# Optimization experiments

Hardware: AMD Instinct MI355X
Metric: run time of the kernel (lower is better)

## Reference

```python
import jax
import jax.numpy as jnp
from jax import lax
import numpy as np

D_MODEL = 2048
BATCH = 1
SEQ = 8192
DEPTH = 2

PLE_DIM = 256
RMS_EPS = 1e-6

MLSTM_HEADS = 4
MLSTM_HEAD_DIM = 256
MLSTM_W = MLSTM_HEADS * MLSTM_HEAD_DIM
MLSTM_CONV = 4
MLSTM_CHUNK = 64
GATE_SOFTCAP = 15.0

RWKV_HEADS = 8
RWKV_HEAD_DIM = 64
RWKV_W = RWKV_HEADS * RWKV_HEAD_DIM
DECAY_LORA = 96
AAA_LORA = 96
GATE_LORA = 256
RWKV_GN_EPS = 64e-5

S5_GROUP = 16
S5_GROUPS = 32
S5_W = S5_GROUP * S5_GROUPS
S5_STATE = 64

FFN_HIDDEN = ((8 * D_MODEL + 3 * 256 - 1) // (3 * 256)) * 256

M_IN = 4 * MLSTM_W + 2 * MLSTM_HEADS
RWKV_IN = 3 * RWKV_W + DECAY_LORA + AAA_LORA + GATE_LORA
N_BRANCH = 3
N_IN = M_IN + RWKV_IN + S5_W + N_BRANCH * D_MODEL
IN_SPLIT = (M_IN, M_IN + RWKV_IN, M_IN + RWKV_IN + S5_W)
RWKV_SPLIT = (RWKV_W, 2 * RWKV_W, 3 * RWKV_W, 3 * RWKV_W + DECAY_LORA, 3 * RWKV_W + DECAY_LORA + AAA_LORA)


def _rmsnorm(x, g):
    xf = x.astype(jnp.float32)
    y = xf * lax.rsqrt(jnp.mean(xf * xf, axis=-1, keepdims=True) + RMS_EPS)
    return (y * g.astype(jnp.float32)).astype(x.dtype)


def _shift(x, n):
    return jnp.pad(x, ((0, 0), (n, 0), (0, 0)))[:, :x.shape[1]]


def _causal_dwconv(x, w):
    out = x * w[0]
    for j in range(1, w.shape[0]):
        out = out + w[j] * _shift(x, j)
    return out


def _token_shift(x, mu):
    return x + (_shift(x, 1) - x) * mu


def _softcap(z):
    return GATE_SOFTCAP * jnp.tanh(z / GATE_SOFTCAP)


def _mlstm(q, k, v, o, ig, fg, norm_g):
    B, T, _ = q.shape
    H, dh, L = MLSTM_HEADS, MLSTM_HEAD_DIM, MLSTM_CHUNK
    nc = T // L
    f32 = jnp.float32

    def to_chunks(z):
        return z.astype(f32).reshape(B, nc, L, H, dh).transpose(1, 0, 3, 2, 4)

    def gate_chunks(z):
        return z.reshape(B, nc, L, H).transpose(1, 0, 3, 2)

    qc = to_chunks(q) * (dh ** -0.5)
    kc = to_chunks(k)
    vc = to_chunks(v)
    ic = gate_chunks(_softcap(ig.astype(f32)))
    logf = jax.nn.log_sigmoid(_softcap(fg.astype(f32)))
    bc = jnp.cumsum(gate_chunks(logf), axis=-1)
    causal = jnp.tril(jnp.ones((L, L), dtype=bool))

    def step(carry, inp):
        C, n, m = carry
        qb, kb, vb, ib, bb = inp
        dmat = bb[..., :, None] - bb[..., None, :] + ib[..., None, :]
        dmat = jnp.where(causal, dmat, -jnp.inf)
        inter = bb + m[..., None]
        m_t = jnp.maximum(inter, jnp.max(dmat, axis=-1))
        s = jnp.einsum('bhtd,bhsd->bhts', qb, kb) * jnp.exp(dmat - m_t[..., None])
        inter_w = jnp.exp(inter - m_t)
        num = jnp.einsum('bhts,bhsd->bhtd', s, vb) + inter_w[..., None] * jnp.einsum('bhtk,bhvk->bhtv', qb, C)
        den = jnp.sum(s, axis=-1) + inter_w * jnp.einsum('bhtk,bhk->bht', qb, n)
        h = num / jnp.maximum(jnp.abs(den), jnp.exp(-m_t))[..., None]
        b_end = bb[..., -1]
        wlog = b_end[..., None] - bb + ib
        m_new = jnp.maximum(b_end + m, jnp.max(wlog, axis=-1))
        decay = jnp.exp(b_end + m - m_new)
        ws = jnp.exp(wlog - m_new[..., None])
        C_new = decay[..., None, None] * C + jnp.einsum('bhs,bhsv,bhsk->bhvk', ws, vb, kb)
        n_new = decay[..., None] * n + jnp.einsum('bhs,bhsk->bhk', ws, kb)
        return (C_new, n_new, m_new), h

    carry0 = (jnp.zeros((B, H, dh, dh), f32), jnp.zeros((B, H, dh), f32), jnp.zeros((B, H), f32))
    _, h = lax.scan(step, carry0, (qc, kc, vc, ic, bc))
    h = h.transpose(1, 0, 3, 2, 4).reshape(B, T, H, dh)
    h = h * lax.rsqrt(jnp.mean(h * h, axis=-1, keepdims=True) + RMS_EPS)
    h = h.reshape(B, T, MLSTM_W) * norm_g.astype(f32)
    return jax.nn.sigmoid(o.astype(f32)) * h


def _rwkv7(r, k, v, wl, al, gl, w0, w2, a0, a2, g2, k_k, k_a, r_k, ln_g, ln_b):
    B, T, _ = r.shape
    H, dh = RWKV_HEADS, RWKV_HEAD_DIM
    f32 = jnp.float32
    r, k, v = r.astype(f32), k.astype(f32), v.astype(f32)
    w = -jax.nn.softplus(-(w0 + jnp.tanh(wl.astype(f32)) @ w2)) - 0.5
    decay = jnp.exp(-jnp.exp(w))
    a = jax.nn.sigmoid(a0 + al.astype(f32) @ a2)
    g = jax.nn.sigmoid(gl.astype(f32)) @ g2
    kk = (k * k_k).reshape(B, T, H, dh)
    kk = kk / jnp.maximum(jnp.sqrt(jnp.sum(kk * kk, axis=-1, keepdims=True)), 1e-12)
    k = k * (1.0 + (a - 1.0) * k_a)

    def heads(z):
        return z.reshape(B, T, H, dh).transpose(1, 0, 2, 3)

    kk_t = kk.transpose(1, 0, 2, 3)

    def step(S, inp):
        r_t, w_t, k_t, v_t, kk_s, a_t = inp
        sa = jnp.einsum('bhvk,bhk->bhv', S, -kk_s)
        S = (S * w_t[:, :, None, :] + sa[..., None] * (kk_s * a_t)[:, :, None, :]
             + v_t[..., None] * k_t[:, :, None, :])
        return S, jnp.einsum('bhvk,bhk->bhv', S, r_t)

    S0 = jnp.zeros((B, H, dh, dh), f32)
    _, y = lax.scan(step, S0, (heads(r), heads(decay), heads(k), heads(v), kk_t, heads(a)))
    y = y.transpose(1, 0, 2, 3)
    mu = jnp.mean(y, axis=-1, keepdims=True)
    var = jnp.mean((y - mu) ** 2, axis=-1, keepdims=True)
    y = ((y - mu) * lax.rsqrt(var + RWKV_GN_EPS)).reshape(B, T, RWKV_W) * ln_g + ln_b
    bonus = jnp.sum((r * k * r_k).reshape(B, T, H, dh), axis=-1, keepdims=True) * v.reshape(B, T, H, dh)
    y = y + bonus.reshape(B, T, RWKV_W)
    return y * g


def _s5(u, a_re, a_im, log_dt, b_re, b_im, c_re, c_im, d, glu_w, glu_b):
    B, T, _ = u.shape
    G, P = S5_GROUPS, S5_GROUP
    uf = u.astype(jnp.float32).reshape(B, T, G, P)
    dt = jnp.exp(log_dt)[:, None]
    mag = jnp.exp(a_re * dt)
    ang = a_im * dt
    abar_re, abar_im = mag * jnp.cos(ang), mag * jnp.sin(ang)
    den = a_re * a_re + a_im * a_im
    nr, ni = abar_re - 1.0, abar_im
    coef_re = (nr * a_re + ni * a_im) / den
    coef_im = (ni * a_re - nr * a_im) / den
    bu_re = jnp.einsum('btgp,gnp->btgn', uf, b_re)
    bu_im = jnp.einsum('btgp,gnp->btgn', uf, b_im)
    x_re = coef_re * bu_re - coef_im * bu_im
    x_im = coef_re * bu_im + coef_im * bu_re
    ar = jnp.broadcast_to(abar_re, x_re.shape)
    ai = jnp.broadcast_to(abar_im, x_re.shape)

    def combine(e1, e2):
        a1r, a1i, b1r, b1i = e1
        a2r, a2i, b2r, b2i = e2
        return (a2r * a1r - a2i * a1i, a2r * a1i + a2i * a1r,
                a2r * b1r - a2i * b1i + b2r, a2r * b1i + a2i * b1r + b2i)

    _, _, s_re, s_im = lax.associative_scan(combine, (ar, ai, x_re, x_im), axis=1)
    y = (jnp.einsum('btgn,gpn->btgp', s_re, c_re) - jnp.einsum('btgn,gpn->btgp', s_im, c_im)
         + d.reshape(G, P) * uf)
    y = jax.nn.gelu(y.reshape(B, T, S5_W))
    return y * jax.nn.sigmoid(y @ glu_w + glu_b)


def setup_inputs(seed: int = 0) -> dict:
    key = jax.random.key(seed)
    ks = iter(jax.random.split(key, 48))
    L = DEPTH
    f32 = jnp.float32

    def nrm(shape, fan_in, scale=1.0):
        return jax.random.normal(next(ks), shape, f32) * (scale * fan_in ** -0.5)

    def gain(shape, center=1.0):
        return center + 0.02 * jax.random.normal(next(ks), shape, f32)

    def unif(shape, lo, hi):
        return jax.random.uniform(next(ks), shape, f32, minval=lo, maxval=hi)

    inputs = {
        'x': jax.random.normal(next(ks), (BATCH, SEQ, D_MODEL), f32),
        'p': jax.random.normal(next(ks), (DEPTH, BATCH, SEQ, PLE_DIM), f32),
        'norm_mix_g': gain((L, D_MODEL)),
        'w_in': nrm((L, D_MODEL, N_IN), D_MODEL),
        'mlstm_conv': nrm((L, MLSTM_CONV, 2 * MLSTM_W), MLSTM_CONV),
        'mlstm_ib': -2.0 + 0.5 * jax.random.normal(next(ks), (L, MLSTM_HEADS), f32),
        'mlstm_fb': unif((L, MLSTM_HEADS), 3.0, 6.0),
        'mlstm_norm_g': gain((L, MLSTM_W)),
        'rwkv_mu': unif((L, RWKV_IN), 0.0, 1.0),
        'rwkv_w0': unif((L, RWKV_W), -6.0, -1.0),
        'rwkv_w2': nrm((L, DECAY_LORA, RWKV_W), DECAY_LORA, 0.1),
        'rwkv_a0': 0.1 * jax.random.normal(next(ks), (L, RWKV_W), f32),
        'rwkv_a2': nrm((L, AAA_LORA, RWKV_W), AAA_LORA, 0.1),
        'rwkv_g2': nrm((L, GATE_LORA, RWKV_W), GATE_LORA),
        'rwkv_kk': gain((L, RWKV_W), 0.85),
        'rwkv_ka': gain((L, RWKV_W)),
        'rwkv_rk': 0.1 * jax.random.normal(next(ks), (L, RWKV_W), f32),
        'rwkv_ln_g': gain((L, RWKV_W)),
        'rwkv_ln_b': 0.01 * jax.random.normal(next(ks), (L, RWKV_W), f32),
        's5_a_re': -0.5 + 0.01 * jax.random.normal(next(ks), (L, S5_GROUPS, S5_STATE), f32),
        's5_a_im': (jnp.pi * jnp.arange(S5_STATE, dtype=f32)
                    + 0.01 * jax.random.normal(next(ks), (L, S5_GROUPS, S5_STATE), f32)),
        's5_log_dt': unif((L, S5_GROUPS), float(np.log(1e-3)), float(np.log(1e-1))),
        's5_b_re': nrm((L, S5_GROUPS, S5_STATE, S5_GROUP), 2 * S5_GROUP),
        's5_b_im': nrm((L, S5_GROUPS, S5_STATE, S5_GROUP), 2 * S5_GROUP),
        's5_c_re': nrm((L, S5_GROUPS, S5_GROUP, S5_STATE), 2 * S5_STATE),
        's5_c_im': nrm((L, S5_GROUPS, S5_GROUP, S5_STATE), 2 * S5_STATE),
        's5_d': jax.random.normal(next(ks), (L, S5_W), f32),
        's5_glu_w': nrm((L, S5_W, S5_W), S5_W),
        's5_glu_b': 0.01 * jax.random.normal(next(ks), (L, S5_W), f32),
        'w_up_m': nrm((L, MLSTM_W, D_MODEL), MLSTM_W),
        'w_up_r': nrm((L, RWKV_W, D_MODEL), RWKV_W),
        'w_up_s': nrm((L, S5_W, D_MODEL), S5_W),
        'w_out': nrm((L, D_MODEL, D_MODEL), D_MODEL),
        'norm_ffn_g': gain((L, D_MODEL)),
        'ffn_w_gate': nrm((L, D_MODEL, FFN_HIDDEN), D_MODEL),
        'ffn_w_up': nrm((L, D_MODEL, FFN_HIDDEN), D_MODEL),
        'ffn_w_down': nrm((L, FFN_HIDDEN, D_MODEL), FFN_HIDDEN),
        'norm_ple_g': gain((L, D_MODEL)),
        'ple_w_gate': nrm((L, D_MODEL, D_MODEL), D_MODEL),
        'ple_w_proj': nrm((L, PLE_DIM, D_MODEL), PLE_DIM),
        'final_norm_g': gain((D_MODEL,)),
    }
    return inputs


def reference(x, p, norm_mix_g, w_in, mlstm_conv, mlstm_ib, mlstm_fb, mlstm_norm_g,
              rwkv_mu, rwkv_w0, rwkv_w2, rwkv_a0, rwkv_a2, rwkv_g2, rwkv_kk, rwkv_ka, rwkv_rk,
              rwkv_ln_g, rwkv_ln_b, s5_a_re, s5_a_im, s5_log_dt, s5_b_re, s5_b_im, s5_c_re,
              s5_c_im, s5_d, s5_glu_w, s5_glu_b, w_up_m, w_up_r, w_up_s, w_out, norm_ffn_g,
              ffn_w_gate, ffn_w_up, ffn_w_down, norm_ple_g, ple_w_gate, ple_w_proj, final_norm_g):
    h = x
    dt = x.dtype
    for i in range(DEPTH):
        xn = _rmsnorm(h, norm_mix_g[i])
# ... rest of the reference not shown
```

## Files before the change

### kernel.hip

```cpp
#include <hip/hip_runtime.h>
#include <hip/hip_cooperative_groups.h>
#include <cstdio>
#include <cstdint>
namespace cg = cooperative_groups;

#define LAS __attribute__((address_space(3)))
typedef unsigned short bh;
typedef short bf16x8 __attribute__((ext_vector_type(8)));
typedef float f32x4 __attribute__((ext_vector_type(4)));
typedef float f32x16 __attribute__((ext_vector_type(16)));
typedef unsigned u32x4 __attribute__((ext_vector_type(4)));
typedef unsigned u32x2 __attribute__((ext_vector_type(2)));

#ifndef PROBE_RW
#define PROBE_RW 1
#define PROBE_ML 1
#endif
#ifndef PROBE_REP_Q
#define PROBE_REP_Q (-1)
#endif
#ifndef SINGLE_LAUNCH
#define SINGLE_LAUNCH 1
#endif

// ... 10 lines not shown
constexpr size_t OFF_WGU = OFF_WO + SZ_SQ;
constexpr size_t OFF_WD = OFF_WGU + SZ_WGU;
constexpr size_t OFF_WPG = OFF_WD + SZ_WD;
constexpr size_t OFF_WPP = OFF_WPG + SZ_SQ;
constexpr size_t OFF_WGLU = OFF_WPP + (size_t)D * 256 * 2;
constexpr size_t OFF_WW2 = OFF_WGLU + (size_t)512 * 512 * 2;
constexpr size_t OFF_WA2 = OFF_WW2 + (size_t)512 * 256 * 2;
constexpr size_t OFF_WG2 = OFF_WA2 + (size_t)512 * 256 * 2;
constexpr size_t OFF_PBF = OFF_WG2 + (size_t)512 * 256 * 2;
constexpr size_t OFF_ABF = OFF_PBF + (size_t)2 * T * 256 * 2;
constexpr size_t OFF_YCAT = OFF_ABF + (size_t)T * D * 2;
constexpr size_t OFF_ZF = OFF_YCAT + (size_t)T * D * 2;
constexpr size_t OFF_ACT = OFF_ZF;
constexpr size_t OFF_MIX32 = OFF_ZF + (size_t)100663296;
constexpr size_t OFF_ZG = OFF_ZF + (size_t)T * ZF_LD * 4;
constexpr size_t SZ_R = (size_t)T * 512 * 4;
constexpr size_t OFF_RR = OFF_ZG + (size_t)T * NGATE * 2;
constexpr size_t OFF_RK = OFF_RR + SZ_R, OFF_RV = OFF_RK + SZ_R, OFF_RKK = OFF_RV + SZ_R, OFF_RW = OFF_RKK + SZ_R, OFF_RB = OFF_RW + SZ_R, OFF_RG = OFF_RB + SZ_R, OFF_RY = OFF_RG + SZ_R;
constexpr size_t OFF_LAW = OFF_RY + SZ_R;
constexpr size_t OFF_LAA = OFF_LAW + (size_t)T * 256 * 2, OFF_LAG = OFF_LAA + (size_t)T * 256 * 2;
constexpr size_t SZ_MB = (size_t)T * 1024 * 2;
constexpr size_t OFF_MQ = OFF_LAG + (size_t)T * 256 * 2, OFF_MK = OFF_MQ + SZ_MB, OFF_MKT = OFF_MK + SZ_MB, OFF_MVT = OFF_MKT + SZ_MB;
constexpr size_t OFF_MI = OFF_MVT + SZ_MB;
constexpr size_t OFF_MBB = OFF_MI + (size_t)4 * T * 4;
constexpr size_t OFF_MBEND = OFF_MBB + (size_t)4 * T * 4;
constexpr size_t OFF_MLOC = OFF_MBEND + 2048, OFF_MSTART = OFF_MLOC + 2048;
constexpr size_t OFF_DN = OFF_MSTART + 2048;
constexpr size_t OFF_NST = OFF_DN + (size_t)4 * NCH * 256 * 4;
constexpr size_t OFF_SEND = OFF_NST + (size_t)4 * NCH * 256 * 4;
constexpr size_t OFF_YS = OFF_SEND + (size_t)32 * NCH * 64 * 8;
constexpr size_t OFF_RZ = OFF_YS + (size_t)T * 512 * 2;
constexpr size_t OFF_RSEND = OFF_RZ + SZ_R;
constexpr size_t OFF_RPEND = OFF_RSEND + (size_t)8 * 4 * 4096 * 4;
constexpr size_t OFF_MINTER2 = OFF_RPEND + (size_t)8 * 4 * 4096 * 4;
constexpr size_t OFF_BAR = OFF_MINTER2;
constexpr size_t WS_TOTAL = OFF_MINTER2 + (size_t)T * 1024 * 4;

struct Params { const float* in[41]; float* out; unsigned char* ws; };
#define KARG4 __attribute__((address_space(4)))
__device__ __forceinline__ const float* karg_in(int i) { const KARG4 char* ka = (const KARG4 char*)__builtin_amdgcn_kernarg_segment_ptr(); return *(const float* const volatile KARG4*)(ka + (size_t)i * 8); }
#define P_IN(i) karg_in(i)
#define P_OUT ((float*)karg_in(41))
#define P_WS ((unsigned char*)karg_in(42))

__device__ __forceinline__ int TIDX() { int t = threadIdx.x; asm volatile("" : "+v"(t)); return t; }
__device__ __forceinline__ int BIDX() { int t = blockIdx.x; asm volatile("" : "+s"(t)); return t; }
__device__ __forceinline__ int GDIM() { int t = gridDim.x; asm volatile("" : "+s"(t)); return t; }
__device__ __forceinline__ bh f2bf(float f) { unsigned u = __float_as_uint(f); u += 0x7fffu + ((u >> 16) & 1u); return (bh)(u >> 16); }
__device__ __forceinline__ float bf2f(bh h) { return __uint_as_float(((unsigned)h) << 16); }
__device__ __forceinline__ unsigned pk2(float lo, float hi) { return (unsigned)f2bf(lo) | ((unsigned)f2bf(hi) << 16); }
__device__ __forceinline__ float sigmoidf_(float x) { return 1.0f / (1.0f + __expf(-x)); }
__device__ __forceinline__ float bperm_f(int srclane, float v) { return __builtin_bit_cast(float, __builtin_amdgcn_ds_bpermute(srclane << 2, __builtin_bit_cast(int, v))); }
template <int CTRL> __device__ __forceinline__ float dpp_f(float x) {
    return __builtin_bit_cast(float, __builtin_amdgcn_update_dpp(0, __builtin_bit_cast(int, x), CTRL, 0xf, 0xf, true));
}
__device__ __forceinline__ float allreduce16(float x) {
    x += dpp_f<0xB1>(x); x += dpp_f<0x4E>(x); x += dpp_f<0x141>(x); x += dpp_f<0x140>(x);
    return x;
}
__device__ __forceinline__ float rl_f(float v, int l) { return __builtin_bit_cast(float, __builtin_amdgcn_readlane(__builtin_bit_cast(int, v), l)); }
__device__ __forceinline__ float wave_sum(float v) {
    v = allreduce16(v);
    return (rl_f(v, 0) + rl_f(v, 16)) + (rl_f(v, 32) + rl_f(v, 48));
}
__device__ __forceinline__ float wave_max(float v) {
    v = fmaxf(v, dpp_f<0xB1>(v)); v = fmaxf(v, dpp_f<0x4E>(v)); v = fmaxf(v, dpp_f<0x141>(v)); v = fmaxf(v, dpp_f<0x140>(v));
    return fmaxf(fmaxf(rl_f(v, 0), rl_f(v, 16)), fmaxf(rl_f(v, 32), rl_f(v, 48)));
}
__device__ __forceinline__ float OZ() { float z = 0.f; asm volatile("" : "+v"(z)); return z; }
#define MFMA16(a, b, c) __builtin_amdgcn_mfma_f32_16x16x32_bf16(a, b, c, 0, 0, 0)
#define MFMA32(a, b, c) __builtin_amdgcn_mfma_f32_32x32x16_bf16(a, b, c, 0, 0, 0)

namespace pg8 {
constexpr int BM = 256, BK = 64, HALF = 128, HTB = HALF * BK * 2, STAGE_BYTES = 8 * HTB, NXCD = 8, WGM = 8;
__device__ __forceinline__ int lds_byte(int r, int c) { const int st = (r >> 4) * 2 + (c >> 5), rr = r & 15, cc = c & 31, ob = rr * 64 + cc * 2; return st * 1024 + (ob ^ (((ob >> 9) & 1) << 5)); }
__device__ __forceinline__ void stage_rc(int b, int& R, int& C) { const int st = b / 1024, sb = b % 1024, swz = sb ^ (((sb >> 9) & 1) << 5); R = (st >> 1) * 16 + swz / 64; C = (st & 1) * 32 + (swz % 64) / 2; }
__device__ __forceinline__ int perm32(int rho) { const int n = rho >> 4, i = rho & 15; return 8 * (i >> 2) + 4 * n + (i & 3); }
struct Unit { int pm, pn; };
struct Gemm { const bh* A; const bh* Bt; int M, N, K, lda, ldb, epi, perm, L; };
struct StaticOrder {
    int nM, nN, nwg, G, c;
    __device__ void init(int M, int N, int G_, int c_) { nM = M / BM; nN = N / BM; nwg = nM * nN; G = G_; c = c_; }
    __device__ bool next(int i, Unit& u) const {
        const long L = (long)i * G + c; if (L >= nwg) return false;
        int wgid = (int)L; { const int q = nwg / NXCD, r = nwg % NXCD, xcd = wgid % NXCD, off = wgid / NXCD; wgid = (xcd < r ? xcd * (q + 1) : r * (q + 1) + (xcd - r) * q) + off; }
        const int nig = WGM * nN, gid = wgid / nig, fm = gid * WGM, gsz = (nM - fm) < WGM ? (nM - fm) : WGM;
        u.pm = fm + ((wgid % nig) % gsz); u.pn = (wgid % nig) / gsz; return true;
    }
};
__device__ __forceinline__ unsigned cvt_pk_bf16(float lo, float hi) { unsigned r; asm volatile("v_cvt_pk_bf16_f32 %0, %1, %2" : "=v"(r) : "v"(lo), "v"(hi)); return r; }

__device__ __forceinline__ void epi_run(const Gemm& g, const f32x4 (&acc)[2][2][4][2], const Unit& u, int wr, int wc, int fr, int fq);
__device__ __forceinline__ void up_rescale(f32x4 (&acc)[2][2][4][2], const Unit& u, int wr, int wc, int fr, int fq, int goff) {
    const bh* zg = (const bh*)(P_WS + OFF_ZG) + goff;
    asm volatile("" : "+v"(fr), "+v"(fq));
    const bh* zrow0 = zg + (size_t)(u.pm * 256 + wr * 64 + fr) * NGATE + u.pn * 256 + wc * 32 + 4 * fq;
#pragma unroll
    for (int ai = 0; ai < 2; ++ai)
#pragma unroll
        for (int mp = 0; mp < 2; ++mp) {
            u32x2 gp[8], gn[8];
#pragma unroll
            for (int mm = 0; mm < 2; ++mm) { const bh* zr = zrow0 + (size_t)(ai * 128 + (mp * 2 + mm) * 16) * NGATE;
#pragma unroll
                for (int bj = 0; bj < 2; ++bj)
#pragma unroll
                    for (int n = 0; n < 2; ++n) { gp[mm * 4 + bj * 2 + n] = *(const u32x2*)(zr + bj * 128 + n * 16); gn[mm * 4 + bj * 2 + n] = *(const u32x2*)(zr + 2048 + bj * 128 + n * 16); } }
            __builtin_amdgcn_sched_barrier(0);
#pragma unroll
            for (int mm = 0; mm < 2; ++mm)
#pragma unroll
                for (int bj = 0; bj < 2; ++bj)
#pragma unroll
                    for (int n = 0; n < 2; ++n) { const u32x2 p = gp[mm * 4 + bj * 2 + n], q = gn[mm * 4 + bj * 2 + n];
                        f32x4 r;
                        r[0] = __uint_as_float(p.x << 16) * __builtin_amdgcn_rcpf(__uint_as_float(q.x << 16)); r[1] = __uint_as_float(p.x & 0xffff0000u) * __builtin_amdgcn_rcpf(__uint_as_float(q.x & 0xffff0000u));
                        r[2] = __uint_as_float(p.y << 16) * __builtin_amdgcn_rcpf(__uint_as_float(q.y << 16)); r[3] = __uint_as_float(p.y & 0xffff0000u) * __builtin_amdgcn_rcpf(__uint_as_float(q.y & 0xffff0000u));
                        acc[ai][bj][mp * 2 + mm][n] *= r; }
            __builtin_amdgcn_sched_barrier(0); }
}
__device__ __forceinline__ void gemm_phase(LAS unsigned char* lds, const Gemm& g, const StaticOrder& S) {
    const int tid = TIDX(), wid = __builtin_amdgcn_readfirstlane(tid >> 6), lane = tid & 63, wr = wid >> 2, wc = wid & 3, fr = lane & 15, fq = lane >> 4;
    const int K = g.K, nt = K / BK;
    unsigned voffA[2], voffB[2];
#pragma unroll
    for (int i = 0; i < 2; ++i) { int R, C; stage_rc(tid * 16 + i * 8192, R, C); const int Rb = g.perm ? ((R & ~31) + perm32(R & 31)) : R;
        voffA[i] = (unsigned)(R * g.lda + C) * 2u; voffB[i] = (unsigned)(Rb * g.ldb + C) * 2u; }
    const size_t kstep = (size_t)(BK * 2);
    const size_t hstepA = (size_t)HALF * g.lda * 2, hstepB = (size_t)HALF * g.ldb * 2;
    const size_t tstepA = 2 * hstepA, tstepB = 2 * hstepB;
    const unsigned ldsw = (unsigned)wid * 1024u;
    const int aoff = lds_byte(wr * 64 + fr, fq * 8), boff = lds_byte(wc * 32 + fr, fq * 8);
#define PG8_SA(b, h) (((b) * 2 + (h)) * HTB)
#define PG8_SB(b, h) ((4 + (b) * 2 + (h)) * HTB)
#define PG8_STAGE(bufoff, gbase, voff) do { _Pragma("unroll") for (int _i = 0; _i < 2; ++_i) \
        __builtin_amdgcn_global_load_lds((const unsigned*)((const char*)(gbase) + (voff)[_i]), (LAS unsigned*)(lds + (bufoff) + ldsw + _i * 8192), 16, 0, 0); } while (0)
#define PG8_LDA(dst, b, h) do { _Pragma("unroll") for (int m = 0; m < 4; ++m) _Pragma("unroll") for (int k = 0; k < 2; ++k) dst[m][k] = *(const LAS bf16x8*)(lds + PG8_SA(b, h) + aoff + m * 2048 + k * 1024); } while (0)
#define PG8_LDB(dst, b, h) do { _Pragma("unroll") for (int n = 0; n < 2; ++n) _Pragma("unroll") for (int k = 0; k < 2; ++k) dst[n][k] = *(const LAS bf16x8*)(lds + PG8_SB(b, h) + boff + n * 2048 + k * 1024); } while (0)
#define PG8_MMA(ai, bj, At, Bt) do { __builtin_amdgcn_s_setprio(1); _Pragma("unroll") for (int m = 0; m < 4; ++m) _Pragma("unroll") for (int n = 0; n < 2; ++n) _Pragma("unroll") for (int k = 0; k < 2; ++k) \
        acc[ai][bj][m][n] = __builtin_amdgcn_mfma_f32_16x16x32_bf16(Bt[n][k], At[m][k], acc[ai][bj][m][n], 0, 0, 0); __builtin_amdgcn_s_setprio(0); } while (0)
#define PG8_WAIT_V(n) asm volatile("s_waitcnt vmcnt(" #n ")" ::: "memory")
#define PG8_WAIT_L(n) asm volatile("s_waitcnt lgkmcnt(" #n ")" ::: "memory")
#define PG8_BAR __builtin_amdgcn_s_barrier()
#define PG8_SCHED __builtin_amdgcn_sched_barrier(0)
    Unit cur, nxt; int ui = 0;
    if (!S.next(0, cur)) return;
    f32x4 acc[2][2][4][2];
    { const float z = OZ();
#pragma unroll
    for (int a = 0; a < 2; ++a)
#pragma unroll
        for (int b = 0; b < 2; ++b)
#pragma unroll
            for (int m = 0; m < 4; ++m)
#pragma unroll
                for (int n = 0; n < 2; ++n) acc[a][b][m][n] = (f32x4){z, z, z, z}; }
    bf16x8 At[4][2], B0[2][2], B1[2][2];
    const char* cA = (const char*)g.A + (size_t)cur.pm * tstepA; const char* cB = (const char*)g.Bt + (size_t)cur.pn * tstepB;
    PG8_STAGE(PG8_SB(0, 0), cB, voffB); PG8_STAGE(PG8_SA(0, 0), cA, voffA); PG8_STAGE(PG8_SB(0, 1), cB + hstepB, voffB); PG8_STAGE(PG8_SA(0, 1), cA + hstepA, voffA);
    if (wr == 1) PG8_BAR;
    PG8_WAIT_V(4); PG8_BAR;
    PG8_STAGE(PG8_SB(1, 0), cB + kstep, voffB); PG8_STAGE(PG8_SA(1, 0), cA + kstep, voffA); PG8_STAGE(PG8_SB(1, 1), cB + hstepB + kstep, voffB);
    PG8_WAIT_V(6); PG8_BAR;
    for (;;) {
        const bool has_next = S.next(ui + 1, nxt);
        const char* nA = has_next ? (const char*)g.A + (size_t)nxt.pm * tstepA : cA; const char* nB = has_next ? (const char*)g.Bt + (size_t)nxt.pn * tstepB : cB;
        for (int t = 0; t < nt; t += 2) {
            if (g.epi == 11 && (t == 16 || t == 24)) up_rescale(acc, cur, wr, wc, fr, fq, t == 16 ? 0 : 2048);
            const bool last = (t == nt - 2);
            const char* a1 = cA + (size_t)(t + 1) * kstep;
            const char* a2 = last ? nA : cA + (size_t)(t + 2) * kstep; const char* b2 = last ? nB : cB + (size_t)(t + 2) * kstep;
            const char* a3 = a2 + kstep; const char* b3 = b2 + kstep;
            PG8_LDB(B0, 0, 0); PG8_SCHED; PG8_LDA(At, 0, 0); PG8_STAGE(PG8_SA(1, 1), a1 + hstepA, voffA);
            PG8_WAIT_L(8); PG8_BAR; PG8_WAIT_L(0); PG8_MMA(0, 0, At, B0); PG8_BAR; PG8_SCHED;
            PG8_LDB(B1, 0, 1); PG8_STAGE(PG8_SB(0, 0), b2, voffB);
            PG8_BAR; PG8_WAIT_L(0); PG8_MMA(0, 1, At, B1); PG8_BAR;
            PG8_LDA(At, 0, 1); PG8_STAGE(PG8_SA(0, 0), a2, voffA);
            PG8_BAR; PG8_WAIT_L(0); PG8_MMA(1, 0, At, B0); PG8_BAR; PG8_SCHED;
            PG8_STAGE(PG8_SB(0, 1), b2 + hstepB, voffB);
            PG8_WAIT_V(6); PG8_BAR; PG8_MMA(1, 1, At, B1); PG8_BAR;
            PG8_LDB(B0, 1, 0); PG8_SCHED; PG8_LDA(At, 1, 0); PG8_STAGE(PG8_SA(0, 1), a2 + hstepA, voffA);
            PG8_WAIT_L(8); PG8_BAR; PG8_WAIT_L(0); PG8_MMA(0, 0, At, B0); PG8_BAR; PG8_SCHED;
            PG8_LDB(B1, 1, 1); PG8_STAGE(PG8_SB(1, 0), b3, voffB);
            PG8_BAR; PG8_WAIT_L(0); PG8_MMA(0, 1, At, B1); PG8_BAR;
            PG8_LDA(At, 1, 1); PG8_STAGE(PG8_SA(1, 0), a3, voffA);
            PG8_BAR; PG8_WAIT_L(0); PG8_MMA(1, 0, At, B0); PG8_BAR; PG8_SCHED;
            PG8_STAGE(PG8_SB(1, 1), b3 + hstepB, voffB);
            PG8_WAIT_V(6); PG8_BAR; PG8_MMA(1, 1, At, B1); PG8_BAR;
        }
        epi_run(g, acc, cur, wr, wc, fr, fq);
        if (!has_next) break;
        { const float z = OZ();
#pragma unroll
        for (int a = 0; a < 2; ++a)
#pragma unroll
            for (int b = 0; b < 2; ++b)
#pragma unroll
                for (int m = 0; m < 4; ++m)
#pragma unroll
                    for (int n = 0; n < 2; ++n) acc[a][b][m][n] = (f32x4){z, z, z, z}; }
        cur = nxt; cA = nA; cB = nB; ++ui;
    }
    PG8_WAIT_V(0);
    if (wr == 0) PG8_BAR;
    PG8_BAR;
#undef PG8_SA
#undef PG8_SB
#undef PG8_STAGE
#undef PG8_LDA
#undef PG8_LDB
#undef PG8_MMA
#undef PG8_WAIT_V
#undef PG8_WAIT_L
#undef PG8_BAR
#undef PG8_SCHED
}
}
using pg8::Unit;
using pg8::cvt_pk_bf16;

#define EPI_FOR_NP(...) \
    _Pragma("unroll") for (int ai = 0; ai < 2; ++ai) _Pragma("unroll") for (int m = 0; m < 4; ++m) { const int row = u.pm * 256 + ai * 128 + wr * 64 + m * 16 + fr; \
    _Pragma("unroll") for (int bj = 0; bj < 2; ++bj) _Pragma("unroll") for (int n = 0; n < 2; ++n) { const int col = u.pn * 256 + bj * 128 + wc * 32 + n * 16 + 4 * fq; const f32x4 v = acc[ai][bj][m][n]; __VA_ARGS__ } }

typedef const f32x4 (&AccRef)[2][2][4][2];

struct EpiWin {
    static constexpr bool PERM = false;
    bh* zg; float* zf;
    __device__ __forceinline__ void operator()(AccRef acc, const Unit& u, int wr, int wc, int fr, int fq) const {
        if (u.pn < 24) {
            EPI_FOR_NP({ u32x2 w; w.x = cvt_pk_bf16(fmaxf(sigmoidf_(v[0]), 1e-6f), fmaxf(sigmoidf_(v[1]), 1e-6f)); w.y = cvt_pk_bf16(fmaxf(sigmoidf_(v[2]), 1e-6f), fmaxf(sigmoidf_(v[3]), 1e-6f)); *(u32x2*)(zg + (size_t)row * NGATE + col) = w; })
        } else {
            EPI_FOR_NP({ *(f32x4*)(zf + (size_t)row * ZF_LD + (col - NGATE)) = v; })
        }
    }
};
struct EpiLoraW {
    static constexpr bool PERM = false;
    const float* w0; float* rw;
    __device__ __forceinline__ void operator()(AccRef acc, const Unit& u, int wr, int wc, int fr, int fq) const {
        EPI_FOR_NP({ const f32x4 b = *(const f32x4*)(w0 + col); f32x4 o;
            _Pragma("unroll") for (int j = 0; j < 4; ++j) { const float x = -(b[j] + v[j]); const float sp = fmaxf(x, 0.f) + log1pf(__expf(-fabsf(x))); o[j] = __expf(-__expf(-sp - 0.5f)); }
            *(f32x4*)(rw + (size_t)row * 512 + col) = o; })
    }
};
struct EpiLoraA {
    static constexpr bool PERM = false;
    const float* a0; const float* ka; const float* rkk; float* rb; float* rk;
    __device__ __forceinline__ void operator()(AccRef acc, const Unit& u, int wr, int wc, int fr, int fq) const {
        EPI_FOR_NP({ const f32x4 b0 = *(const f32x4*)(a0 + col); const f32x4 kav = *(const f32x4*)(ka + col); const size_t o = (size_t)row * 512 + col;
            const f32x4 kkv = *(const f32x4*)(rkk + o); f32x4 kv = *(const f32x4*)(rk + o); f32x4 bo;
            _Pragma("unroll") for (int j = 0; j < 4; ++j) { const float a = sigmoidf_(b0[j] + v[j]); bo[j] = -(kkv[j] * a); kv[j] = kv[j] * (1.0f + (a - 1.0f) * kav[j]); }
            *(f32x4*)(rb + o) = bo; *(f32x4*)(rk + o) = kv; })
    }
};
struct EpiStoreF32 {
    static constexpr bool PERM = false;
    float* o; int ld;
    __device__ __forceinline__ void operator()(AccRef acc, const Unit& u, int wr, int wc, int fr, int fq) const {
        EPI_FOR_NP({ *(f32x4*)(o + (size_t)row * ld + col) = v; })
    }
};
struct EpiGlu {
    static constexpr bool PERM = false;
    const bh* ys; const float* gb; bh* ycat;
    __device__ __forceinline__ void operator()(AccRef acc, const Unit& u, int wr, int wc, int fr, int fq) const {
        EPI_FOR_NP({ const f32x4 b = *(const f32x4*)(gb + col); const u32x2 y2 = *(const u32x2*)(ys + (size_t)row * 512 + col);
            const float y0 = __uint_as_float(y2.x << 16), y1 = __uint_as_float(y2.x & 0xffff0000u), y2f = __uint_as_float(y2.y << 16), y3 = __uint_as_float(y2.y & 0xffff0000u);
            u32x2 w; w.x = cvt_pk_bf16(y0 * sigmoidf_(v[0] + b[0]), y1 * sigmoidf_(v[1] + b[1])); w.y = cvt_pk_bf16(y2f * sigmoidf_(v[2] + b[2]), y3 * sigmoidf_(v[3] + b[3]));
            *(u32x2*)(ycat + (size_t)row * D + 1536 + col) = w; })
    }
};
template <int MODE> struct EpiUp {
    static constexpr bool PERM = false;
    const bh* zg; float* mix; bh* mixed;
    __device__ __forceinline__ void operator()(AccRef acc, const Unit& u, int wr, int wc, int fr, int fq) const {
        EPI_FOR_NP({ const u32x2 g2 = *(const u32x2*)(zg + (size_t)row * NGATE + col);
            f32x4 g; g[0] = __uint_as_float(g2.x << 16); g[1] = __uint_as_float(g2.x & 0xffff0000u); g[2] = __uint_as_float(g2.y << 16); g[3] = __uint_as_float(g2.y & 0xffff0000u);
            f32x4 r = g * v; float* mp = mix + (size_t)row * D + col;
            if (MODE >= 1) r += *(const f32x4*)mp;
            if (MODE <= 1) *(f32x4*)mp = r;
            else { u32x2 w; w.x = cvt_pk_bf16(r[0], r[1]); w.y = cvt_pk_bf16(r[2], r[3]); *(u32x2*)(mixed + (size_t)row * D + col) = w; } })
    }
};
struct EpiUpF {
    static constexpr bool PERM = false;
    const bh* zg; bh* mixed;
    __device__ __forceinline__ void operator()(AccRef acc, const Unit& u, int wr, int wc, int fr, int fq) const {
#pragma unroll
        for (int ai = 0; ai < 2; ++ai) { u32x2 gg[16];
#pragma unroll
            for (int m = 0; m < 4; ++m)
#pragma unroll
                for (int bj = 0; bj < 2; ++bj)
#pragma unroll
                    for (int n = 0; n < 2; ++n) gg[m * 4 + bj * 2 + n] = *(const u32x2*)(zg + (size_t)(u.pm * 256 + ai * 128 + wr * 64 + m * 16 + fr) * NGATE + u.pn * 256 + bj * 128 + wc * 32 + n * 16 + 4 * fq);
            __builtin_amdgcn_sched_barrier(0);
#pragma unroll
            for (int m = 0; m < 4; ++m)
#pragma unroll
                for (int bj = 0; bj < 2; ++bj)
#pragma unroll
                    for (int n = 0; n < 2; ++n) { const u32x2 g2 = gg[m * 4 + bj * 2 + n]; const f32x4 v = acc[ai][bj][m][n];
                        u32x2 w; w.x = cvt_pk_bf16(__uint_as_float(g2.x << 16) * v[0], __uint_as_float(g2.x & 0xffff0000u) * v[1]); w.y = cvt_pk_bf16(__uint_as_float(g2.y << 16) * v[2], __uint_as_float(g2.y & 0xffff0000u) * v[3]);
                        *(u32x2*)(mixed + (size_t)(u.pm * 256 + ai * 128 + wr * 64 + m * 16 + fr) * D + u.pn * 256 + bj * 128 + wc * 32 + n * 16 + 4 * fq) = w; }
            __builtin_amdgcn_sched_barrier(0); }
    }
};
struct EpiRes {
    static constexpr bool PERM = false;
    float* h;
    __device__ __forceinline__ void operator()(AccRef acc, const Unit& u, int wr, int wc, int fr, int fq) const {
#pragma unroll
        for (int ai = 0; ai < 2; ++ai)
#pragma unroll
            for (int mp = 0; mp < 2; ++mp) { f32x4 hv[8];
#pragma unroll
                for (int mm = 0; mm < 2; ++mm)
#pragma unroll
                    for (int bj = 0; bj < 2; ++bj)
#pragma unroll
                        for (int n = 0; n < 2; ++n) hv[mm * 4 + bj * 2 + n] = *(const f32x4*)(h + (size_t)(u.pm * 256 + ai * 128 + wr * 64 + (mp * 2 + mm) * 16 + fr) * D + u.pn * 256 + bj * 128 + wc * 32 + n * 16 + 4 * fq);
                __builtin_amdgcn_sched_barrier(0);
#pragma unroll
                for (int mm = 0; mm < 2; ++mm)
#pragma unroll
                    for (int bj = 0; bj < 2; ++bj)
#pragma unroll
                        for (int n = 0; n < 2; ++n) *(f32x4*)(h + (size_t)(u.pm * 256 + ai * 128 + wr * 64 + (mp * 2 + mm) * 16 + fr) * D + u.pn * 256 + bj * 128 + wc * 32 + n * 16 + 4 * fq) = hv[mm * 4 + bj * 2 + n] + acc[ai][bj][mp * 2 + mm][n];
                __builtin_amdgcn_sched_barrier(0); }
    }
};
struct EpiFfn {
    static constexpr bool PERM = true;
    bh* act;
    __device__ __forceinline__ void operator()(AccRef acc, const Unit& u, int wr, int wc, int fr, int fq) const {
#pragma unroll
        for (int ai = 0; ai < 2; ++ai)
#pragma unroll
            for (int m = 0; m < 4; ++m) { const int row = u.pm * 256 + ai * 128 + wr * 64 + m * 16 + fr; const int col = u.pn * 128 + wc * 32 + 8 * fq;
                float o[8];
#pragma unroll
                for (int n = 0; n < 2; ++n)
#pragma unroll
                    for (int j = 0; j < 4; ++j) { const float gte = acc[ai][0][m][n][j], up = acc[ai][1][m][n][j]; o[n * 4 + j] = gte * sigmoidf_(gte) * up; }
                u32x4 w; w.x = cvt_pk_bf16(o[0], o[1]); w.y = cvt_pk_bf16(o[2], o[3]); w.z = cvt_pk_bf16(o[4], o[5]); w.w = cvt_pk_bf16(o[6], o[7]);
                *(u32x4*)(act + (size_t)row * FH + col) = w; }
    }
};
struct EpiPle {
    static constexpr bool PERM = false;
    float* h; const float* tmp;
    __device__ __forceinline__ void operator()(AccRef acc, const Unit& u, int wr, int wc, int fr, int fq) const {
// ... 672 lines not shown
    unsigned sum, cnt, mine, sp = 0u;
    for (;;) {
        sum = 0u; cnt = 0u; mine = 0u;
#pragma unroll
        for (unsigned j = 0; j < 16; ++j) { const unsigned c = xb_ld(&bar[XB_XCNT(j)]); sum += c; cnt += (c > 0u) ? 1u : 0u; mine = (j == x) ? c : mine; }
        if (sum == G) break;
        __builtin_amdgcn_s_sleep(1);
        if ((++sp & 255u) == 0u) { if (xb_ld(&bar[XB_TMO])) break; if (sp > XB_SPIN_CAP) { atomicAdd(&bar[XB_TMO], 1u); break; } }
    }
    nloc = mine > 0u ? mine : 1u; nx = cnt > 0u ? cnt : 1u;
}

__device__ __forceinline__ void xcd_barrier(const XcdBarrier& b) {
    asm volatile("s_waitcnt vmcnt(0)" ::: "memory");
    __syncthreads();
    if (threadIdx.x == 0) {
        unsigned* bar = b.bar;
        __builtin_amdgcn_s_waitcnt(0);
        unsigned nloc = b.st[0], nx = b.st[1];
        if (nloc == 0u) { xcd_barrier_complete(bar, b.x, nloc, nx); b.st[0] = nloc; b.st[1] = nx; }
        const unsigned old = xb_add(&bar[XB_XSUB(b.x)], 1u);
        const unsigned gen = old / nloc;
        if (old + 1u == (gen + 1u) * nloc) {
            __builtin_amdgcn_fence(__ATOMIC_RELEASE, "agent");
            asm volatile("s_waitcnt vmcnt(0)" ::: "memory");
            const unsigned og = xb_add(&bar[XB_TOP], 1u);
            const unsigned tg = og / nx;
            if (og + 1u == (tg + 1u) * nx) xb_add(&bar[XB_TOPGEN], 1u);
            else XB_SPIN(xb_ld(&bar[XB_TOPGEN]) == tg, bar);
            __builtin_amdgcn_fence(__ATOMIC_ACQUIRE, "agent");
            xb_add(&bar[XB_XGEN(b.x)], 1u);
            asm volatile("s_waitcnt vmcnt(0)" ::: "memory");
        } else {
            XB_SPIN(xb_ld(&bar[XB_XGEN(b.x)]) == gen, bar);
            __builtin_amdgcn_fence(__ATOMIC_ACQUIRE, "agent");
            asm volatile("s_waitcnt vmcnt(0)" ::: "memory");
        }
    }
    __syncthreads();
}


constexpr int NPHASE = 27;
__global__ void __launch_bounds__(512, 2) hybrid_fwd(Params p, int ph_lo, int ph_hi, int rep_q) {
    extern __shared__ __attribute__((aligned(16))) unsigned char smem_raw[];
    LAS unsigned char* lds = (LAS unsigned char*)smem_raw;
    cg::grid_group grid = cg::this_grid();
    volatile LAS unsigned* xst = (volatile LAS unsigned*)(lds + 131072);
    if (threadIdx.x < 2) xst[threadIdx.x] = 0u;
    __syncthreads();
    { XcdBarrier b0 = xcd_barrier_post((unsigned*)(P_WS + OFF_BAR), xst); (void)b0; }
    for (int ph = ph_lo; ph < ph_hi; ++ph) {
        if (ph == ph_lo + 1) grid.sync();
        else if (ph > ph_lo) { XcdBarrier xb; xb.bar = (unsigned*)(P_WS + OFF_BAR); xb.x = xb_xcc_id(); xb.st = xst; xcd_barrier(xb); }
        if (ph == 26) {
            const int gw = BIDX() * 8 + (TIDX() >> 6), NGW = GDIM() * 8, lane = TIDX() & 63;
            for (int r = gw; r < T; r += NGW) { float* x = P_OUT + (size_t)r * D; f32x4 v[8]; float s = 0.f;
#pragma unroll
                for (int j = 0; j < 8; ++j) { v[j] = *(const f32x4*)(x + j * 256 + lane * 4); s += (v[j][0] * v[j][0] + v[j][1] * v[j][1]) + (v[j][2] * v[j][2] + v[j][3] * v[j][3]); }
                const float rstd = rsqrtf(wave_sum(s) * (1.0f / D) + 1e-6f);
#pragma unroll
                for (int j = 0; j < 8; ++j) { const f32x4 gg = *(const f32x4*)(P_IN(40) + j * 256 + lane * 4); *(f32x4*)(x + j * 256 + lane * 4) = v[j] * rstd * gg; } }
            continue;
        }
        const int L = ph / 13, q = ph % 13;
#ifdef ONLY_Q
        if (q != ONLY_Q) continue;
#endif
        const int nrep = (q == rep_q) ? 2 : 1;
        for (int rep = 0; rep < nrep; ++rep) {
        if (rep) grid.sync();
        switch (q) {
        case 0: phase_conv(p, L, lds); break;
        case 2: phase_prep(p, L, lds); break;
        case 4: phase_scan(p, L, lds); break;
        case 5: phase_post(p, L, lds); break;
        case 8: phase_rmsnorm(p, P_IN(33) + (size_t)L * D); break;
        case 11: phase_rmsnorm(p, P_IN(37) + (size_t)L * D); break;
        default: break;
        }
        for (int i = 0; i < 3; ++i) {
            pg8::Gemm g;
            if (!make_gemm(p, L, q, i, g)) break;
            pg8::StaticOrder S; S.init(T, g.N, GDIM(), BIDX());
            pg8::gemm_phase(lds, g, S);
        }
        if (q == 3) phase_s5c(p, L, lds);
        }
    }
}

extern "C" void kernel_launch(void* const* d_in, const int* in_sizes, int n_in, void* d_out, int out_size, void* d_ws, size_t ws_size, hipStream_t stream) {
    constexpr size_t kDynLds = 131072 + 64;
    static int grid_blocks = 0;
    if (!grid_blocks) {
        int dev = 0, cus = 0, per_cu = 0;
        (void)hipGetDevice(&dev);
        (void)hipDeviceGetAttribute(&cus, hipDeviceAttributeMultiprocessorCount, dev);
        (void)hipFuncSetAttribute((const void*)hybrid_fwd, hipFuncAttributeMaxDynamicSharedMemorySize, (int)kDynLds);
        (void)hipOccupancyMaxActiveBlocksPerMultiprocessor(&per_cu, hybrid_fwd, 512, kDynLds);
        if (per_cu > 1) per_cu = 1;
        grid_blocks = cus * per_cu;
        if (ws_size < WS_TOTAL) fprintf(stderr, "workspace too small: %zu < %zu\n", ws_size, (size_t)WS_TOTAL);
    }
    Params p{};
    for (int i = 0; i < 41; ++i) p.in[i] = (const float*)d_in[i];
    p.out = (float*)d_out; p.ws = (unsigned char*)d_ws;
    (void)hipMemsetAsync((char*)d_ws + OFF_BAR, 0, XCD_BAR_WORDS * 4, stream);
#if SINGLE_LAUNCH
    int lo = 0, hi = NPHASE, rq = PROBE_REP_Q;
    void* args[] = {&p, &lo, &hi, &rq};
    hipError_t e = hipLaunchCooperativeKernel((const void*)hybrid_fwd, dim3(grid_blocks), dim3(512), args, kDynLds, stream);
    if (e != hipSuccess) fprintf(stderr, "cooperative launch failed: %s (grid %d)\n", hipGetErrorString(e), grid_blocks);
#else
    for (int ph = 0; ph < NPHASE; ++ph) {
        int lo = ph, hi = ph + 1, rq = -1;
        void* args[] = {&p, &lo, &hi, &rq};
        hipError_t e = hipLaunchCooperativeKernel((const void*)hybrid_fwd, dim3(grid_blocks), dim3(512), args, kDynLds, stream);
        if (e != hipSuccess) fprintf(stderr, "cooperative launch failed: %s (grid %d)\n", hipGetErrorString(e), grid_blocks);
    }
#endif
}
```

Baseline: 4.729 ms.

## Batch epilogue global loads ahead of compute and stagger phase-3 GEMM block offsets

The LoRA-W, LoRA-A and GLU GEMM epilogues now hoist per-column bias loads out of the row loops. They also batch the per-row global loads into register arrays behind sched_barriers, so the memory latency overlaps instead of serialising with each sigmoid or softplus. In phase 3 the StaticOrder start index is shifted by 64 blocks for each successive GEMM, and a negative index returns no work. Those blocks sit out later small GEMMs and can move on to phase_s5c or the grid sync sooner. The cost is higher register pressure in the epilogues and uneven block usage across the phase-3 GEMMs.

```diff
diff --git a/kernel.hip b/kernel.hip
--- a/kernel.hip
+++ b/kernel.hip
@@ -116,7 +116,7 @@
     int nM, nN, nwg, G, c;
     __device__ void init(int M, int N, int G_, int c_) { nM = M / BM; nN = N / BM; nwg = nM * nN; G = G_; c = c_; }
     __device__ bool next(int i, Unit& u) const {
-        const long L = (long)i * G + c; if (L >= nwg) return false;
+        const long L = (long)i * G + c; if (c < 0 || L >= nwg) return false;
         int wgid = (int)L; { const int q = nwg / NXCD, r = nwg % NXCD, xcd = wgid % NXCD, off = wgid / NXCD; wgid = (xcd < r ? xcd * (q + 1) : r * (q + 1) + (xcd - r) * q) + off; }
         const int nig = WGM * nN, gid = wgid / nig, fm = gid * WGM, gsz = (nM - fm) < WGM ? (nM - fm) : WGM;
         u.pm = fm + ((wgid % nig) % gsz); u.pn = (wgid % nig) / gsz; return true;
@@ -258,6 +258,11 @@
     _Pragma("unroll") for (int bj = 0; bj < 2; ++bj) _Pragma("unroll") for (int n = 0; n < 2; ++n) { const int col = u.pn * 256 + bj * 128 + wc * 32 + n * 16 + 4 * fq; const f32x4 v = acc[ai][bj][m][n]; __VA_ARGS__ } }
 
 typedef const f32x4 (&AccRef)[2][2][4][2];
+#define EPI_GRP8(...) \
+    _Pragma("unroll") for (int mm = 0; mm < 2; ++mm) _Pragma("unroll") for (int bj = 0; bj < 2; ++bj) _Pragma("unroll") for (int n = 0; n < 2; ++n) { \
+        const int idx = mm * 4 + bj * 2 + n; const int row = u.pm * 256 + ai * 128 + wr * 64 + (mp * 2 + mm) * 16 + fr; const int col = u.pn * 256 + bj * 128 + wc * 32 + n * 16 + 4 * fq; \
+        const f32x4 v = acc[ai][bj][mp * 2 + mm][n]; (void)idx; (void)row; (void)col; (void)v; __VA_ARGS__ }
+#define EPI_GROUPS _Pragma("unroll") for (int ai = 0; ai < 2; ++ai) _Pragma("unroll") for (int mp = 0; mp < 2; ++mp)
 
 struct EpiWin {
     static constexpr bool PERM = false;
@@ -274,7 +279,13 @@
     static constexpr bool PERM = false;
     const float* w0; float* rw;
     __device__ __forceinline__ void operator()(AccRef acc, const Unit& u, int wr, int wc, int fr, int fq) const {
-        EPI_FOR_NP({ const f32x4 b = *(const f32x4*)(w0 + col); f32x4 o;
+        f32x4 bb[2][2];
+#pragma unroll
+        for (int bj = 0; bj < 2; ++bj)
+#pragma unroll
+            for (int n = 0; n < 2; ++n) bb[bj][n] = *(const f32x4*)(w0 + u.pn * 256 + bj * 128 + wc * 32 + n * 16 + 4 * fq);
+        __builtin_amdgcn_sched_barrier(0);
+        EPI_FOR_NP({ const f32x4 b = bb[bj][n]; f32x4 o;
             _Pragma("unroll") for (int j = 0; j < 4; ++j) { const float x = -(b[j] + v[j]); const float sp = fmaxf(x, 0.f) + log1pf(__expf(-fabsf(x))); o[j] = __expf(-__expf(-sp - 0.5f)); }
             *(f32x4*)(rw + (size_t)row * 512 + col) = o; })
     }
@@ -283,10 +294,28 @@
     static constexpr bool PERM = false;
     const float* a0; const float* ka; const float* rkk; float* rb; float* rk;
     __device__ __forceinline__ void operator()(AccRef acc, const Unit& u, int wr, int wc, int fr, int fq) const {
-        EPI_FOR_NP({ const f32x4 b0 = *(const f32x4*)(a0 + col); const f32x4 kav = *(const f32x4*)(ka + col); const size_t o = (size_t)row * 512 + col;
-            const f32x4 kkv = *(const f32x4*)(rkk + o); f32x4 kv = *(const f32x4*)(rk + o); f32x4 bo;
-            _Pragma("unroll") for (int j = 0; j < 4; ++j) { const float a = sigmoidf_(b0[j] + v[j]); bo[j] = -(kkv[j] * a); kv[j] = kv[j] * (1.0f + (a - 1.0f) * kav[j]); }
-            *(f32x4*)(rb + o) = bo; *(f32x4*)(rk + o) = kv; })
+        f32x4 b0s[2][2], kas[2][2];
+#pragma unroll
+        for (int bj = 0; bj < 2; ++bj)
+#pragma unroll
+            for (int n = 0; n < 2; ++n) { const int c0 = u.pn * 256 + bj * 128 + wc * 32 + n * 16 + 4 * fq; b0s[bj][n] = *(const f32x4*)(a0 + c0); kas[bj][n] = *(const f32x4*)(ka + c0); }
+#pragma unroll
+        for (int ai = 0; ai < 2; ++ai)
+#pragma unroll
+            for (int m = 0; m < 4; ++m) { const int row = u.pm * 256 + ai * 128 + wr * 64 + m * 16 + fr; f32x4 kkq[4], kq[4];
+#pragma unroll
+                for (int bj = 0; bj < 2; ++bj)
+#pragma unroll
+                    for (int n = 0; n < 2; ++n) { const size_t o = (size_t)row * 512 + u.pn * 256 + bj * 128 + wc * 32 + n * 16 + 4 * fq; kkq[bj * 2 + n] = *(const f32x4*)(rkk + o); kq[bj * 2 + n] = *(const f32x4*)(rk + o); }
+                __builtin_amdgcn_sched_barrier(0);
+#pragma unroll
+                for (int bj = 0; bj < 2; ++bj)
+#pragma unroll
+                    for (int n = 0; n < 2; ++n) { const size_t o = (size_t)row * 512 + u.pn * 256 + bj * 128 + wc * 32 + n * 16 + 4 * fq;
+                        const f32x4 v = acc[ai][bj][m][n]; const f32x4 b0 = b0s[bj][n]; const f32x4 kav = kas[bj][n]; const f32x4 kkv = kkq[bj * 2 + n]; f32x4 kv = kq[bj * 2 + n]; f32x4 bo;
+                        _Pragma("unroll") for (int j = 0; j < 4; ++j) { const float a = sigmoidf_(b0[j] + v[j]); bo[j] = -(kkv[j] * a); kv[j] = kv[j] * (1.0f + (a - 1.0f) * kav[j]); }
+                        *(f32x4*)(rb + o) = bo; *(f32x4*)(rk + o) = kv; }
+                __builtin_amdgcn_sched_barrier(0); }
     }
 };
 struct EpiStoreF32 {
@@ -300,10 +329,19 @@
     static constexpr bool PERM = false;
     const bh* ys; const float* gb; bh* ycat;
     __device__ __forceinline__ void operator()(AccRef acc, const Unit& u, int wr, int wc, int fr, int fq) const {
-        EPI_FOR_NP({ const f32x4 b = *(const f32x4*)(gb + col); const u32x2 y2 = *(const u32x2*)(ys + (size_t)row * 512 + col);
-            const float y0 = __uint_as_float(y2.x << 16), y1 = __uint_as_float(y2.x & 0xffff0000u), y2f = __uint_as_float(y2.y << 16), y3 = __uint_as_float(y2.y & 0xffff0000u);
-            u32x2 w; w.x = cvt_pk_bf16(y0 * sigmoidf_(v[0] + b[0]), y1 * sigmoidf_(v[1] + b[1])); w.y = cvt_pk_bf16(y2f * sigmoidf_(v[2] + b[2]), y3 * sigmoidf_(v[3] + b[3]));
-            *(u32x2*)(ycat + (size_t)row * D + 1536 + col) = w; })
+        f32x4 gbs[2][2];
+#pragma unroll
+        for (int bj = 0; bj < 2; ++bj)
+#pragma unroll
+            for (int n = 0; n < 2; ++n) gbs[bj][n] = *(const f32x4*)(gb + u.pn * 256 + bj * 128 + wc * 32 + n * 16 + 4 * fq);
+        EPI_GROUPS { u32x2 yq[8];
+            EPI_GRP8({ yq[idx] = *(const u32x2*)(ys + (size_t)row * 512 + col); })
+            __builtin_amdgcn_sched_barrier(0);
+            EPI_GRP8({ const f32x4 b = gbs[bj][n]; const u32x2 y2 = yq[idx];
+                const float y0 = __uint_as_float(y2.x << 16), y1 = __uint_as_float(y2.x & 0xffff0000u), y2f = __uint_as_float(y2.y << 16), y3 = __uint_as_float(y2.y & 0xffff0000u);
+                u32x2 w; w.x = cvt_pk_bf16(y0 * sigmoidf_(v[0] + b[0]), y1 * sigmoidf_(v[1] + b[1])); w.y = cvt_pk_bf16(y2f * sigmoidf_(v[2] + b[2]), y3 * sigmoidf_(v[3] + b[3]));
+                *(u32x2*)(ycat + (size_t)row * D + 1536 + col) = w; })
+            __builtin_amdgcn_sched_barrier(0); }
     }
 };
 template <int MODE> struct EpiUp {
@@ -1142,7 +1180,7 @@
         for (int i = 0; i < 3; ++i) {
             pg8::Gemm g;
             if (!make_gemm(p, L, q, i, g)) break;
-            pg8::StaticOrder S; S.init(T, g.N, GDIM(), BIDX());
+            pg8::StaticOrder S; S.init(T, g.N, GDIM(), (q == 3) ? BIDX() - 64 * i : BIDX());
             pg8::gemm_phase(lds, g, S);
         }
         if (q == 3) phase_s5c(p, L, lds);
```

Result: no change. 4.710 ms (-0.4%).
